# Optimization experiments

Measured on AMD Instinct MI355X. Metric: run time of the kernel, lower is better.

## Reference

```python
import math
import jax
import jax.numpy as jnp
from jax import lax

D_MODEL = 2048
BATCH = 8
SEQ = 2048
DEPTH = 2

GRID_W = 64
CTX_LEN = 256
EPS = 1e-6
N_SUB = 3
N_MOD = 3 * N_SUB
D_FF = 5632
MIX_WIDTH = D_MODEL
S5_WIDTH = D_MODEL // 2
S5_GROUP = 16
S5_GROUPS = S5_WIDTH // S5_GROUP
S5_STATE = 64
NA_HEADS = 8
NA_HEAD_DIM = 128
NA_WIDTH = NA_HEADS * NA_HEAD_DIM
NA_KH_MAX = 8
NA_KW = 16
EVEN_IN = S5_WIDTH + 3 * NA_WIDTH
HY_WIDTH = D_MODEL // 2
HY_ORDER = 2
HY_SHORT = 3
HY_BANDS = 16
HY_EMB = 1 + 2 * HY_BANDS
HY_HIDDEN = 64
HY_N_MID = 2
HY_DECAY_TARGET = 1e-2
HY_FAST_PCT = 0.3
HY_SLOW_PCT = 1.5
HY_FILTER_STD = 0.007
SSD_INNER = D_MODEL // 2
SSD_HEAD_DIM = 64
SSD_HEADS = SSD_INNER // SSD_HEAD_DIM
SSD_GROUPS = 4
SSD_STATE = 128
SSD_CONV = 3
SSD_CHUNK = 128
SSD_BC = SSD_GROUPS * SSD_STATE
SSD_XBC = SSD_INNER + 2 * SSD_BC
ODD_IN = 3 * HY_WIDTH + SSD_INNER + SSD_XBC + 2 * SSD_HEADS
F32 = jnp.float32


def _rmsnorm(x, g):
    xf = x.astype(F32)
    y = xf * lax.rsqrt(jnp.mean(xf * xf, axis=-1, keepdims=True) + EPS)
    return (y * g.astype(F32)).astype(x.dtype)


def _pre(h, g, m, i):
    return _rmsnorm(h, g) * (1 + m[:, 3 * i + 1]) + m[:, 3 * i]


def _swiglu(h, wg, wu, wd):
    return (jax.nn.silu(h @ wg) * (h @ wu)) @ wd


def _dwconv(u, w, b):
    k = w.shape[0]
    y = lax.conv_general_dilated(u, w[:, None, :].astype(u.dtype), (1,), [(k // 2, k // 2)],
                                 dimension_numbers=('NWC', 'WIO', 'NWC'),
                                 feature_group_count=u.shape[-1])
    return y + b.astype(u.dtype)


def _lin_combine(left, right):
    a_l, b_l = left
    a_r, b_r = right
    return a_l * a_r, a_r * b_l + b_r


def _s5_discretize(a_re, a_im, log_dt, b_re, b_im):
    lam = lax.complex(a_re.astype(F32), a_im.astype(F32))
    dt = jnp.exp(log_dt.astype(F32))[:, None]
    a_bar = jnp.exp(lam * dt)
    b_bar = ((a_bar - 1.0) / lam)[..., None] * lax.complex(b_re.astype(F32), b_im.astype(F32))
    return a_bar, b_bar


def _s5_scan(u, a_bar, b_bar, s0, reverse):
    if reverse:
        u = jnp.flip(u, 1)
    bu = jnp.einsum('gph,blgh->blgp', b_bar, u.astype(jnp.complex64))
    if s0 is not None:
        bu = bu.at[:, 0].add(a_bar * s0)
    a = jnp.broadcast_to(a_bar, (1,) + bu.shape[1:])
    _, s = lax.associative_scan(_lin_combine, (a, bu), axis=1)
    final = s[:, -1]
    if reverse:
        s = jnp.flip(s, 1)
    return s, final


def _s5_readout(c_mat, s):
    return jnp.einsum('ghp,blgp->blgh', c_mat, s).real


def _s5_mixer(uc, ul, a_re, a_im, log_dt, b_re, b_im, c_re, c_im, d, glu_w, glu_b, ctx_out):
    def grp(u):
        return u.astype(F32).reshape(u.shape[0], u.shape[1], S5_GROUPS, S5_GROUP)
    uc, ul = grp(uc), grp(ul)
    d = d.astype(F32)
    yl = d * ul
    yc = d * uc if ctx_out else None
    for k, rev in ((0, False), (1, True)):
        a_bar, b_bar = _s5_discretize(a_re[k], a_im[k], log_dt[k], b_re[k], b_im[k])
        c_mat = lax.complex(c_re[k].astype(F32), c_im[k].astype(F32))
        sc, fin = _s5_scan(uc, a_bar, b_bar, None, rev)
        sl, _ = _s5_scan(ul, a_bar, b_bar, fin, rev)
        yl = yl + _s5_readout(c_mat, sl)
        if ctx_out:
            yc = yc + _s5_readout(c_mat, sc)

    def glu(y):
        y = jax.nn.gelu(y.reshape(y.shape[0], y.shape[1], S5_WIDTH))
        return y * jax.nn.sigmoid(y @ glu_w.astype(F32) + glu_b.astype(F32))
    return (glu(yc) if ctx_out else None), glu(yl)


def _split_qkv(p):
    qkv = p[..., S5_WIDTH:].reshape(p.shape[0], p.shape[1], 3, NA_HEADS, NA_HEAD_DIM)
    return qkv[:, :, 0], qkv[:, :, 1], qkv[:, :, 2]


def _na_latent(q, k, v, kc, vc, rpb):
    bsz, length, heads, hd = q.shape
    rows = length // GRID_W
    kh = min(NA_KH_MAX, rows)
    scale = hd ** -0.5
    qg = q.reshape(bsz, rows, GRID_W, heads, hd)
    kg = k.reshape(bsz, rows, GRID_W, heads, hd)
    vg = v.reshape(bsz, rows, GRID_W, heads, hd)
    col = jnp.arange(GRID_W)
    cs = jnp.clip(col - NA_KW // 2, 0, GRID_W - NA_KW)
    col_mask = (col[None, :] >= cs[:, None]) & (col[None, :] < cs[:, None] + NA_KW)
    dc_idx = jnp.clip(col[None, :] - col[:, None] + NA_KW - 1, 0, 2 * NA_KW - 2)
    rpb_c = rpb.astype(F32)[:, :, dc_idx]
    n_loc = kh * GRID_W

    def row_block(r):
        rs = jnp.clip(r - kh // 2, 0, rows - kh)
        qr = lax.dynamic_index_in_dim(qg, r, axis=1, keepdims=False)
        kr = lax.dynamic_slice_in_dim(kg, rs, kh, axis=1)
        vr = lax.dynamic_slice_in_dim(vg, rs, kh, axis=1)
        dr_idx = rs + jnp.arange(kh) - r + NA_KH_MAX - 1
        bias = jnp.transpose(rpb_c[:, dr_idx], (0, 2, 1, 3))
        s_loc = jnp.einsum('bqhd,bjkhd->bhqjk', qr, kr).astype(F32) * scale + bias[None]
        s_loc = jnp.where(col_mask[None, None, :, None, :], s_loc, -jnp.inf)
        s_ctx = jnp.einsum('bqhd,bchd->bhqc', qr, kc).astype(F32) * scale
        p = jax.nn.softmax(jnp.concatenate([s_loc.reshape(bsz, heads, GRID_W, n_loc), s_ctx], -1), axis=-1)
        p_loc = p[..., :n_loc].reshape(bsz, heads, GRID_W, kh, GRID_W).astype(v.dtype)
        p_ctx = p[..., n_loc:].astype(v.dtype)
        return (jnp.einsum('bhqjk,bjkhd->bqhd', p_loc, vr)
                + jnp.einsum('bhqc,bchd->bqhd', p_ctx, vc))

    out = lax.map(row_block, jnp.arange(rows))
    return jnp.transpose(out, (1, 0, 2, 3, 4)).reshape(bsz, length, heads * hd)


def _attend_dense(q, k, v):
    s = jnp.einsum('bqhd,bkhd->bhqk', q, k).astype(F32) * q.shape[-1] ** -0.5
    p = jax.nn.softmax(s, axis=-1).astype(v.dtype)
    return jnp.einsum('bhqk,bkhd->bqhd', p, v).reshape(q.shape[0], q.shape[1], -1)


def _even_mixer(hc, hl, w_in, w_out, s5_params, rpb, ctx_out):
    pc = hc @ w_in
    pl = hl @ w_in
    s5_c, s5_l = _s5_mixer(pc[..., :S5_WIDTH], pl[..., :S5_WIDTH], *s5_params, ctx_out)
    qc, kc, vc = _split_qkv(pc)
    ql, kl, vl = _split_qkv(pl)
    yl = jnp.concatenate([s5_l, _na_latent(ql, kl, vl, kc, vc, rpb)], axis=-1) @ w_out
    if not ctx_out:
        return None, yl
    yc = jnp.concatenate([s5_c, _attend_dense(qc, kc, vc)], axis=-1) @ w_out
    return yc, yl


def _hyena_filters(length, w_in, b_in, w_mid, b_mid, w_out, freq):
    t = jnp.linspace(0.0, 1.0, length, dtype=F32)[:, None]
    w = 2.0 * math.pi * jnp.arange(length, dtype=F32)[:, None] / length
    f = jnp.linspace(1e-4, HY_BANDS - 1, HY_BANDS, dtype=F32)[None, :]
    z = jnp.concatenate([t, jnp.cos(f * w), -jnp.sin(f * w)], axis=-1)
    freq = freq.astype(F32)
    h = jnp.sin(freq * (z @ w_in.astype(F32) + b_in.astype(F32)))
    for i in range(HY_N_MID):
        h = jnp.sin(freq * (h @ w_mid[i].astype(F32) + b_mid[i].astype(F32)))
    h = (h @ w_out.astype(F32)).reshape(length, HY_ORDER, 2, HY_WIDTH)
    max_decay = math.log(HY_DECAY_TARGET) / HY_FAST_PCT
    min_decay = math.log(HY_DECAY_TARGET) / HY_SLOW_PCT
    deltas = jnp.abs(jnp.linspace(min_decay, max_decay, HY_WIDTH, dtype=F32))
    decay = jnp.exp(-t * deltas[None, :])
    return h * decay[:, None, None, :]


def _bidir_fftconv(u, h_fwd, h_bwd, bias):
    length, ch = h_fwd.shape
    n = 2 * length
    k = jnp.concatenate([h_fwd, jnp.zeros((1, ch), F32), jnp.flip(h_bwd[1:], 0)], axis=0)
    uf = jnp.fft.rfft(u.astype(F32), n=n, axis=1)
    kf = jnp.fft.rfft(k, n=n, axis=0)
    y = jnp.fft.irfft(uf * kf[None], n=n, axis=1)[:, :length]
    return y + u.astype(F32) * bias.astype(F32)


def _hyena(p, short_w, short_b, w_in, b_in, w_mid, b_mid, w_out, freq, fbias):
    x1, x2, v = jnp.split(_dwconv(p, short_w, short_b).astype(F32), 3, axis=-1)
    h = _hyena_filters(p.shape[1], w_in, b_in, w_mid, b_mid, w_out, freq)
    z = x1 * _bidir_fftconv(v, h[:, 0, 0], h[:, 0, 1], fbias[0])
    return x2 * _bidir_fftconv(z, h[:, 1, 0], h[:, 1, 1], fbias[1])


def _ssd_chunked(x, dt, a, b, c, s0, with_output):
    bsz, length = x.shape[:2]
    q = min(SSD_CHUNK, length)
    nc = length // q
    e = SSD_HEADS // SSD_GROUPS
    xdt = (x * dt[..., None]).reshape(bsz, nc, q, SSD_GROUPS, e, SSD_HEAD_DIM)
    cum = jnp.cumsum((dt * a).reshape(bsz, nc, q, SSD_GROUPS, e), axis=2)
    bq = b.reshape(bsz, nc, q, SSD_GROUPS, SSD_STATE)
    xdt_w = xdt * jnp.exp(cum[:, :, -1:] - cum)[..., None]
    states = jnp.einsum('bcsgn,bcsgep->bcgepn', bq, xdt_w)
    chunk_decay = jnp.exp(cum[:, :, -1])
    if s0 is None:
        s0 = jnp.zeros((bsz, SSD_GROUPS, e, SSD_HEAD_DIM, SSD_STATE), F32)

    def step(s, inp):
        st, dec = inp
        return s * dec[..., None, None] + st, s
    s_final, s_prev = lax.scan(step, s0, (jnp.moveaxis(states, 1, 0), jnp.moveaxis(chunk_decay, 1, 0)))
    if not with_output:
        return None, s_final
    cq = c.reshape(bsz, nc, q, SSD_GROUPS, SSD_STATE)
    seg = cum[:, :, :, None] - cum[:, :, None, :]
    tri = jnp.tril(jnp.ones((q, q), bool))[None, None, :, :, None, None]
    lmat = jnp.exp(jnp.where(tri, seg, -jnp.inf))
    cb = jnp.einsum('bclgn,bcsgn->bclsg', cq, bq)
    y_diag = jnp.einsum('bclsge,bcsgep->bclgep', cb[..., None] * lmat, xdt)
# ... rest of the reference not shown
```

## Files before the change

### kernel.hip

```cpp
#include <hip/hip_runtime.h>
#include <cstdio>
#include <cstdint>
#define REP_CODE -1
namespace pg8 {
#define PG8_LAS __attribute__((address_space(3)))
typedef unsigned short bf16_t;
typedef short bf16x8 __attribute__((ext_vector_type(8)));
typedef float f32x4 __attribute__((ext_vector_type(4)));
typedef unsigned u32x4 __attribute__((ext_vector_type(4)));
constexpr int BM = 256, BK = 64, HALF = 128, HTB = HALF * BK * 2  , STAGE_BYTES = 8 * HTB, NXCD = 8, WGM = 8;

__host__ __device__ __forceinline__ int lds_byte(int r, int c) { const int st = (r >> 4) * 2 + (c >> 5), rr = r & 15, cc = c & 31, ob = rr * 64 + cc * 2; return st * 1024 + (ob ^ (((ob >> 9) & 1) << 5)); }
__host__ __device__ __forceinline__ void stage_rc(int b, int& R, int& C) { const int st = b / 1024, sb = b % 1024, swz = sb ^ (((sb >> 9) & 1) << 5); R = (st >> 1) * 16 + swz / 64; C = (st & 1) * 32 + (swz % 64) / 2; }
__host__ __device__ __forceinline__ int perm32(int rho) { const int n = rho >> 4, i = rho & 15; return 8 * (i >> 2) + 4 * n + (i & 3); }

struct Unit { int pm, pn, kq; };
struct Gemm { const bf16_t* A; const bf16_t* Bt; int M, N, K; int ld = 0; int kcb = 0; };


struct StaticOrder {
    int nM, nN, nwg, G, c;
    __host__ __device__ void init(int M, int N, int G_, int c_) { nM = M / BM; nN = N / BM; nwg = nM * nN; G = G_; c = c_; }
    __host__ __device__ bool next(int i, Unit& u) const {
        const long L = (long)i * G + c; if (L >= nwg) return false;
// ... 68 lines not shown
#pragma unroll
                for (int m = 0; m < 4; ++m) { const int row = row0 + ai * HALF + m * 16; float h[8]; hrow(acc, ai, m, rs[row], cg0, cg1, cu0, cu1, h);
                    bf16_t* rowp = O + (size_t)row * ldc + col0;
                    u32x4 w; w.x = cvt_pk_bf16(h[0], h[1]); w.y = cvt_pk_bf16(h[2], h[3]); w.z = cvt_pk_bf16(h[4], h[5]); w.w = cvt_pk_bf16(h[6], h[7]);
                    *(u32x4*)rowp = w; }
        }
    }
};
struct EpiResid {
    static constexpr bool PERM = false, AFTER_DRAIN = false;
    const float* baseL; const float* baseC; float* out; const float* modv; int gidx; float scale;
    __device__ __forceinline__ void operator()(const f32x4 (&acc)[2][2][4][2], const Unit& u, int wr, int wc, int fr, int fq) const {
        const int pm = u.pm, r = pm < 64 ? (pm >> 3) : 8;
        const float* gv = modv + (size_t)r * 18432 + gidx * 2048;
        const float* base = pm < 64 ? baseL + (size_t)pm * 256 * 2048 : baseC + (size_t)(pm - 64) * 256 * 2048;
        float* o = out + (size_t)pm * 256 * 2048;
        const int rowl = wr * 64 + fr, col0 = u.pn * BM + wc * 32 + 4 * fq;
        f32x4 gvv[2][2];
#pragma unroll
        for (int bj = 0; bj < 2; ++bj)
#pragma unroll
            for (int n = 0; n < 2; ++n) gvv[bj][n] = *(const f32x4*)(gv + col0 + bj * HALF + n * 16) * scale;
#pragma unroll
        for (int ai = 0; ai < 2; ++ai)
#pragma unroll
            for (int m = 0; m < 4; ++m) { const size_t off = (size_t)(rowl + ai * HALF + m * 16) * 2048 + col0;
#pragma unroll
                for (int bj = 0; bj < 2; ++bj)
#pragma unroll
                    for (int n = 0; n < 2; ++n) { const f32x4 bs = *(const f32x4*)(base + off + bj * HALF + n * 16); *(f32x4*)(o + off + bj * HALF + n * 16) = bs + gvv[bj][n] * acc[ai][bj][m][n]; }
                asm volatile("" ::: "memory"); }
    }
};
struct EpiPlain {
    static constexpr bool PERM = true, AFTER_DRAIN = false;
    bf16_t* O; int ldc; float* DT;
    __device__ __forceinline__ void operator()(const f32x4 (&acc)[2][2][4][2], const Unit& u, int wr, int wc, int fr, int fq) const {
        const int row0 = u.pm * BM + wr * 64 + fr;
        if (u.pn * BM >= ldc) {
            if (DT != nullptr && wc == 0) {
#pragma unroll
                for (int ai = 0; ai < 2; ++ai)
#pragma unroll
                    for (int m = 0; m < 4; ++m) { float* rowp = DT + (size_t)(row0 + ai * HALF + m * 16) * 32 + 8 * fq;
                        *(f32x4*)(rowp) = acc[ai][0][m][0]; *(f32x4*)(rowp + 4) = acc[ai][0][m][1]; }
            }
            return;
        }
        const int col0 = u.pn * BM + wc * 32 + 8 * fq;
#pragma unroll
        for (int ai = 0; ai < 2; ++ai)
#pragma unroll
            for (int m = 0; m < 4; ++m) { bf16_t* rowp = O + (size_t)(row0 + ai * HALF + m * 16) * ldc + col0;
#pragma unroll
                for (int bj = 0; bj < 2; ++bj) { const f32x4 v0 = acc[ai][bj][m][0], v1 = acc[ai][bj][m][1];
                    u32x4 w; w.x = cvt_pk_bf16(v0[0], v0[1]); w.y = cvt_pk_bf16(v0[2], v0[3]); w.z = cvt_pk_bf16(v1[0], v1[1]); w.w = cvt_pk_bf16(v1[2], v1[3]);
                    *(u32x4*)(rowp + bj * HALF) = w; } }
    }
};
struct EpiPlainI8 {
    static constexpr bool PERM = true, AFTER_DRAIN = false;
    bf16_t* O; int ldc; float* DT; const float* rs; const float* cs;
    __device__ __forceinline__ void operator()(const f32x4 (&acc)[2][2][4][2], const Unit& u, int wr, int wc, int fr, int fq) const {
        const int row0 = u.pm * BM + wr * 64 + fr, col0 = u.pn * BM + wc * 32 + 8 * fq;
        if (u.pn * BM >= ldc) {
            if (DT != nullptr && wc == 0) { const f32x4 c0 = *(const f32x4*)(cs + col0), c1 = *(const f32x4*)(cs + col0 + 4);
#pragma unroll
                for (int ai = 0; ai < 2; ++ai)
#pragma unroll
                    for (int m = 0; m < 4; ++m) { const int row = row0 + ai * HALF + m * 16; const float r = rs[row]; float* rowp = DT + (size_t)row * 32 + 8 * fq; f32x4 o0, o1;
#pragma unroll
                        for (int j = 0; j < 4; ++j) { o0[j] = (float)__float_as_int(acc[ai][0][m][0][j]) * (r * c0[j]); o1[j] = (float)__float_as_int(acc[ai][0][m][1][j]) * (r * c1[j]); }
                        *(f32x4*)(rowp) = o0; *(f32x4*)(rowp + 4) = o1; }
            }
            return;
        }
        f32x4 cv[2][2];
#pragma unroll
        for (int bj = 0; bj < 2; ++bj) { cv[bj][0] = *(const f32x4*)(cs + col0 + bj * HALF); cv[bj][1] = *(const f32x4*)(cs + col0 + bj * HALF + 4); }
#pragma unroll
        for (int ai = 0; ai < 2; ++ai)
#pragma unroll
            for (int m = 0; m < 4; ++m) { const int row = row0 + ai * HALF + m * 16; const float r = rs[row]; bf16_t* rowp = O + (size_t)row * ldc + col0;
#pragma unroll
                for (int bj = 0; bj < 2; ++bj) { float v[8];
#pragma unroll
                    for (int j = 0; j < 4; ++j) { v[j] = (float)__float_as_int(acc[ai][bj][m][0][j]) * (r * cv[bj][0][j]); v[4 + j] = (float)__float_as_int(acc[ai][bj][m][1][j]) * (r * cv[bj][1][j]); }
                    u32x4 w; w.x = cvt_pk_bf16(v[0], v[1]); w.y = cvt_pk_bf16(v[2], v[3]); w.z = cvt_pk_bf16(v[4], v[5]); w.w = cvt_pk_bf16(v[6], v[7]);
                    *(u32x4*)(rowp + bj * HALF) = w; } }
    }
};
struct EpiResidPart {
    static constexpr bool PERM = false, AFTER_DRAIN = false;
    float* part; const float* modv; int gidx; float scale;
    __device__ __forceinline__ void operator()(const f32x4 (&acc)[2][2][4][2], const Unit& u, int wr, int wc, int fr, int fq) const {
        const float* gv = modv + (size_t)8 * 18432 + gidx * 2048;
        float* o = part + ((size_t)u.kq * 2048 + (size_t)(u.pm - 64) * 256) * 2048;
        const int rowl = wr * 64 + fr, col0 = u.pn * BM + wc * 32 + 4 * fq;
        f32x4 gvv[2][2];
#pragma unroll
        for (int bj = 0; bj < 2; ++bj)
#pragma unroll
            for (int n = 0; n < 2; ++n) gvv[bj][n] = *(const f32x4*)(gv + col0 + bj * HALF + n * 16) * scale;
#pragma unroll
        for (int ai = 0; ai < 2; ++ai)
#pragma unroll
            for (int m = 0; m < 4; ++m) { const size_t off = (size_t)(rowl + ai * HALF + m * 16) * 2048 + col0;
#pragma unroll
                for (int bj = 0; bj < 2; ++bj)
#pragma unroll
                    for (int n = 0; n < 2; ++n) *(f32x4*)(o + off + bj * HALF + n * 16) = gvv[bj][n] * acc[ai][bj][m][n];
                asm volatile("" ::: "memory"); }
    }
};
struct SplitCtxOrder {
    int G, c, ns;
    __device__ bool next(int i, Unit& u) const { const long L = (long)i * G + c; if (L >= 64 * ns) return false; u.kq = (int)(L % ns); const int q = (int)(L / ns); u.pn = q & 7; u.pm = 64 + (q >> 3); return true; }
    __device__ __forceinline__ void a_ready(const Unit&) const {}
    __device__ __forceinline__ void done(const Unit&) const {}
};
struct OddInOrder {
    StaticOrder S; int G, c;
    __device__ void init(int G_, int c_) { S.init(16384, 6400, G_, c_); G = G_; c = c_; }
    __device__ bool next(int i, Unit& u) const { const long L = (long)i * G + c; if (L < 1600) return S.next(i, u); const int l2 = (int)(L - 1600); if (l2 >= 72) return false; u.pm = 64 + (l2 & 7); u.pn = 16 + (l2 >> 3); u.kq = 0; return true; }
    __device__ __forceinline__ void a_ready(const Unit&) const {}
    __device__ __forceinline__ void done(const Unit&) const {}
};
struct EpiGlu {
    static constexpr bool PERM = true, AFTER_DRAIN = false;
    const bf16_t* G; const float* bias; bf16_t* O;
    __device__ __forceinline__ void operator()(const f32x4 (&acc)[2][2][4][2], const Unit& u, int wr, int wc, int fr, int fq) const {
        const int row0 = u.pm * BM + wr * 64 + fr, col0 = u.pn * BM + wc * 32 + 8 * fq;
#pragma unroll
        for (int ai = 0; ai < 2; ++ai)
#pragma unroll
            for (int m = 0; m < 4; ++m) { const size_t row = (size_t)(row0 + ai * HALF + m * 16);
#pragma unroll
                for (int bj = 0; bj < 2; ++bj) { const int c = col0 + bj * HALF;
                    const u32x4 gw = *(const u32x4*)(G + row * 1024 + c);
                    const f32x4 b0 = *(const f32x4*)(bias + c), b1 = *(const f32x4*)(bias + c + 4);
                    const f32x4 v0 = acc[ai][bj][m][0] + b0, v1 = acc[ai][bj][m][1] + b1;
                    float o[8];
#pragma unroll
                    for (int j = 0; j < 4; ++j) { const unsigned gq = gw[j]; const float ga = __uint_as_float(gq << 16), gb = __uint_as_float(gq & 0xffff0000u);
                        const float sa = (j < 2) ? v0[2 * j] : v1[2 * j - 4], sb = (j < 2) ? v0[2 * j + 1] : v1[2 * j - 3];
                        o[2 * j] = ga * fast_sigmoid(sa); o[2 * j + 1] = gb * fast_sigmoid(sb); }
                    u32x4 w; w.x = cvt_pk_bf16(o[0], o[1]); w.y = cvt_pk_bf16(o[2], o[3]); w.z = cvt_pk_bf16(o[4], o[5]); w.w = cvt_pk_bf16(o[6], o[7]);
                    *(u32x4*)(O + row * 2048 + c) = w; } }
    }
};
typedef int i32x4 __attribute__((ext_vector_type(4)));
template <bool I8> __device__ __forceinline__ f32x4 mma_step(bf16x8 b, bf16x8 a, f32x4 c) {
#if defined(I8_VIA_BF16)
    if constexpr (I8) { const i32x4 bi = __builtin_bit_cast(i32x4, b), ai = __builtin_bit_cast(i32x4, a); const i32x4 ci = __builtin_bit_cast(i32x4, c); f32x4 r = (f32x4){(float)ci[0], (float)ci[1], (float)ci[2], (float)ci[3]};
#pragma unroll
        for (int h = 0; h < 2; ++h) { bf16x8 bb, aa;
#pragma unroll
            for (int j = 0; j < 8; ++j) { const int wb = bi[2 * h + (j >> 2)], wa = ai[2 * h + (j >> 2)]; const float fb = (float)((wb << (24 - 8 * (j & 3))) >> 24), fa = (float)((wa << (24 - 8 * (j & 3))) >> 24);
                bb[j] = (short)(__float_as_uint(fb) >> 16); aa[j] = (short)(__float_as_uint(fa) >> 16); }
            r = __builtin_amdgcn_mfma_f32_16x16x32_bf16(bb, aa, r, 0, 0, 0); }
        return __builtin_bit_cast(f32x4, (i32x4){(int)r[0], (int)r[1], (int)r[2], (int)r[3]}); }
#endif
    if constexpr (I8) return __builtin_bit_cast(f32x4, __builtin_amdgcn_mfma_i32_16x16x64_i8(__builtin_bit_cast(i32x4, b), __builtin_bit_cast(i32x4, a), __builtin_bit_cast(i32x4, c), 0, 0, 0));
    else return __builtin_amdgcn_mfma_f32_16x16x32_bf16(b, a, c, 0, 0, 0);
}
typedef int i32x8 __attribute__((ext_vector_type(8)));
// ... 887 lines not shown
}
__device__ __forceinline__ void hyena_prep_phase(Frame& F) {
    const bf16* P1 = (const bf16*)(F.ws + WS_BIG); const float* sw = F.in[I_HYSW]; const float* sb = F.in[I_HYSB]; const int lane = F.lane;
    LAS unsigned* tile = (LAS unsigned*)(F.lds + F.wave * 16384);
    LAS float* wl = (LAS float*)(F.lds + F.wave * 16384 + 9216);
    for (int item = F.gw; item < 3 * 16 * NB * 32; item += F.ngw) {
        const int tb = item & 31, b = (item >> 5) & 7, cbk = (item >> 8) & 15, part = item >> 12;
        const int col0 = part * 1024 + cbk * 64, t0 = tb * 64;
        wl[lane] = sw[col0 + lane]; wl[64 + lane] = sw[3072 + col0 + lane]; wl[128 + lane] = sw[6144 + col0 + lane]; wl[192 + lane] = sb[col0 + lane];
        const bf16* base = P1 + (size_t)(b * SEQ) * ODD_LD + col0 + 8 * (lane & 7);
#pragma unroll
        for (int i = 0; i < 9; ++i) { const int tl = (lane >> 3) + 8 * i, t = t0 - 1 + tl;
            if (tl < 66) { v4u v = (v4u){0u, 0u, 0u, 0u}; if (t >= 0 && t < SEQ) v = *(const v4u*)(base + (size_t)t * ODD_LD);
                LAS unsigned* tp = tile + tl * 33 + 4 * (lane & 7); tp[0] = v.x; tp[1] = v.y; tp[2] = v.z; tp[3] = v.w; } }
        asm volatile("s_waitcnt lgkmcnt(0)" ::: "memory");
        bf16* dst = (bf16*)(F.ws + (part == 0 ? WS_X1C : part == 1 ? WS_X2C : WS_VC)) + ((size_t)(cbk * 64) * NB + b) * SEQ + t0 + lane;
#pragma unroll 4
        for (int cp = 0; cp < 32; ++cp) { const unsigned a = tile[lane * 33 + cp], m = tile[(lane + 1) * 33 + cp], n = tile[(lane + 2) * 33 + cp];
            const float y0 = wl[2 * cp] * bf2f(a & 0xffffu) + wl[64 + 2 * cp] * bf2f(m & 0xffffu) + wl[128 + 2 * cp] * bf2f(n & 0xffffu) + wl[192 + 2 * cp];
            const float y1 = wl[2 * cp + 1] * bf2f(a >> 16) + wl[64 + 2 * cp + 1] * bf2f(m >> 16) + wl[128 + 2 * cp + 1] * bf2f(n >> 16) + wl[192 + 2 * cp + 1];
            dst[(size_t)(2 * cp) * NB * SEQ] = (bf16)f2bf(y0); dst[(size_t)(2 * cp + 1) * NB * SEQ] = (bf16)f2bf(y1); }
        asm volatile("s_waitcnt lgkmcnt(0)" ::: "memory");
    }
}
__device__ __forceinline__ void hyena_conv_phase(Frame& F, int order) {
    LAS float* kf = (LAS float*)F.lds; LAS float* ub = kf + 4096;
    const float* FILT = (const float*)(F.ws + WS_FILT); const bf16* U = (const bf16*)(F.ws + (order == 0 ? WS_VC : WS_ZC)); const bf16* GT = (const bf16*)(F.ws + (order == 0 ? WS_X1C : WS_X2C));
    bf16* ZC = (bf16*)(F.ws + WS_ZC); bf16* MIX = (bf16*)(F.ws + WS_MIX);
    for (int c = blockIdx.x; c < 1024; c += F.G) {
        __syncthreads();
        for (int i = F.tid; i < 4096; i += 512) kf[i] = i < 4095 ? FILT[(size_t)(order * 1024 + c) * 4096 + i] : 0.f;
        for (int i = F.tid; i < NB * SEQ; i += 512) ub[i] = bf2f(U[(size_t)c * NB * SEQ + i]);
        __syncthreads();
        float acc[4][8];
#pragma unroll
        for (int i = 0; i < 4; ++i)
#pragma unroll
            for (int b = 0; b < 8; ++b) acc[i][b] = 0.f;
        const LAS float* kp = kf + F.tid + 2047;
#pragma unroll 2
        for (int s = 0; s < SEQ; ++s) {
            float u8[8];
#pragma unroll
            for (int b = 0; b < 8; ++b) u8[b] = ub[b * SEQ + s];
#pragma unroll
            for (int i = 0; i < 4; ++i) { const float kv = kp[512 * i - s];
#pragma unroll
                for (int b = 0; b < 8; ++b) acc[i][b] += kv * u8[b]; } }
        const float fb = F.in[I_HYFBIAS][order * 1024 + c];
#pragma unroll
        for (int i = 0; i < 4; ++i) { const int t = F.tid + 512 * i;
#pragma unroll
            for (int b = 0; b < 8; ++b) { const float gt = bf2f(GT[((size_t)c * NB + b) * SEQ + t]); const float v = gt * (acc[i][b] + ub[b * SEQ + t] * fb);
                if (order == 0) ZC[((size_t)c * NB + b) * SEQ + t] = (bf16)f2bf(v); else MIX[((size_t)b * SEQ + t) * DM + c] = (bf16)f2bf(v); } }
    }
    __syncthreads();
}

constexpr int HY_CPY = 16384, HY_CPYS = 8224, HY_UB = HY_CPY + 8 * HY_CPYS, HY_UBS = 4112;
__device__ __forceinline__ void hyena_mfma_phase(Frame& F, int order) {
    LAS unsigned char* L = F.lds; LAS float* kf = (LAS float*)L;
    const float* FILT = (const float*)(F.ws + WS_FILT); const bf16* U = (const bf16*)(F.ws + (order == 0 ? WS_VC : WS_ZC)); const bf16* GT = (const bf16*)(F.ws + (order == 0 ? WS_X1C : WS_X2C));
    bf16* OUT = (bf16*)(F.ws + (order == 0 ? WS_ZC : WS_X1C));
    const int lane = F.lane, w = F.wave, i = lane & 15, gq = lane >> 4, tid = F.tid;
    f32x4 kfr[2]; v4u ubr[4];
    int c = blockIdx.x;
    if (c < 1024) {
#pragma unroll
        for (int q = 0; q < 2; ++q) kfr[q] = *(const f32x4*)(FILT + (size_t)(order * 1024 + c) * 4096 + 4 * (tid + 512 * q));
#pragma unroll
        for (int q = 0; q < 4; ++q) { const int qq = tid + 512 * q; ubr[q] = *(const v4u*)(U + ((size_t)c * NB + (qq >> 8)) * SEQ + (qq & 255) * 8); } }
    for (; c < 1024; c += F.G) {
        __syncthreads();
#pragma unroll
        for (int q = 0; q < 2; ++q) { f32x4 v = kfr[q]; if (tid + 512 * q == 1023) v.w = 0.f; *(LAS f32x4*)(kf + 4 * (tid + 512 * q)) = v; }
#pragma unroll
        for (int q = 0; q < 4; ++q) { const int qq = tid + 512 * q; *(LAS v4u*)(L + HY_UB + (qq >> 8) * HY_UBS + (qq & 255) * 16) = ubr[q]; }
        { const int cn = c + F.G; if (cn < 1024) {
#pragma unroll
            for (int q = 0; q < 2; ++q) kfr[q] = *(const f32x4*)(FILT + (size_t)(order * 1024 + cn) * 4096 + 4 * (tid + 512 * q));
#pragma unroll
            for (int q = 0; q < 4; ++q) { const int qq = tid + 512 * q; ubr[q] = *(const v4u*)(U + ((size_t)cn * NB + (qq >> 8)) * SEQ + (qq & 255) * 8); } } }
        __syncthreads();
        for (int q = tid; q < 8 * 512; q += 512) { const int a = q >> 9, y8 = q & 511; unsigned o[4];
#pragma unroll
            for (int j = 0; j < 4; ++j) { const int x0 = 8 * y8 + a + 2 * j, x1 = x0 + 1; const float v0 = x0 <= 4094 ? kf[4094 - x0] : 0.f, v1 = x1 <= 4094 ? kf[4094 - x1] : 0.f; o[j] = pk2(v0, v1); }
            *(LAS v4u*)(L + HY_CPY + a * HY_CPYS + y8 * 16) = (v4u){o[0], o[1], o[2], o[3]}; }
        __syncthreads();
        v2u gg[16];
        if (i < 8) {
#pragma unroll
            for (int j = 0; j < 16; ++j) gg[j] = *(const v2u*)(GT + ((size_t)c * NB + i) * SEQ + 256 * w + 16 * j + 4 * gq); }
        f32x4 acc[16];
        for (int rep_ = 0; rep_ < (REP_CODE == 2011 ? 2 : 1); ++rep_) {
#pragma unroll
        for (int j = 0; j < 16; ++j) { acc[j] = (f32x4){0.f, 0.f, 0.f, 0.f}; asm volatile("" : "+v"(acc[j])); }
        const int a = (7 - i) & 7, ybase = 2040 + 8 * gq - 8 * (i >> 3) - 256 * w;
        const LAS unsigned char* ap = L + HY_CPY + a * HY_CPYS + 2 * ybase;
        const LAS unsigned char* bp = L + HY_UB + (i & 7) * HY_UBS + 16 * gq;
        bf16x8v fr[16];
#pragma unroll
        for (int dd = 0; dd < 16; ++dd) fr[(dd + 1) & 15] = *(const LAS bf16x8v*)(ap + 32 * (dd - 15));
        for (int ks0 = 0; ks0 < 64; ks0 += 8) {
#pragma unroll
            for (int kk = 0; kk < 8; ++kk) { const int ks = ks0 + kk;
                fr[(2 * kk + 15) & 15] = *(const LAS bf16x8v*)(ap + 32 * (2 * ks - 1)); fr[(2 * kk) & 15] = *(const LAS bf16x8v*)(ap + 32 * (2 * ks));
                const bf16x8v bfr = *(const LAS bf16x8v*)(bp + 64 * ks);
#pragma unroll
                for (int j = 0; j < 16; ++j) acc[j] = __builtin_amdgcn_mfma_f32_16x16x32_bf16(fr[(2 * kk - j + 16) & 15], bfr, acc[j], 0, 0, 0); }
        }
        }
        if (i < 8) { const float fb = F.in[I_HYFBIAS][order * 1024 + c];
#pragma unroll
            for (int j = 0; j < 16; ++j) { const int t = 256 * w + 16 * j + 4 * gq; const v2u uu = *(const LAS v2u*)(L + HY_UB + i * HY_UBS + 2 * t);
                const float o0 = bf2f(gg[j].x & 0xffffu) * (acc[j][0] + bf2f(uu.x & 0xffffu) * fb), o1 = bf2f(gg[j].x >> 16) * (acc[j][1] + bf2f(uu.x >> 16) * fb);
                const float o2 = bf2f(gg[j].y & 0xffffu) * (acc[j][2] + bf2f(uu.y & 0xffffu) * fb), o3 = bf2f(gg[j].y >> 16) * (acc[j][3] + bf2f(uu.y >> 16) * fb);
                *(v2u*)(OUT + ((size_t)c * NB + i) * SEQ + t) = (v2u){pk2(o0, o1), pk2(o2, o3)}; } }
    }
    __syncthreads();
}
__device__ __forceinline__ void hyena_untranspose_phase(Frame& F) {
    const bf16* YC = (const bf16*)(F.ws + WS_X1C); bf16* MIX = (bf16*)(F.ws + WS_MIX); const int lane = F.lane;
    LAS float* tile = (LAS float*)(F.lds + F.wave * 16640);
    for (int item = F.gw; item < 16 * NB * 32; item += F.ngw) {
        const int tb = item & 31, b = (item >> 5) & 7, cbk = item >> 8;
        const bf16* src = YC + ((size_t)(cbk * 64) * NB + b) * SEQ + tb * 64 + lane;
        for (int cc = 0; cc < 64; ++cc) tile[cc * 65 + lane] = bf2f(src[(size_t)cc * NB * SEQ]);
        asm volatile("s_waitcnt lgkmcnt(0)" ::: "memory");
        bf16* dst = MIX + (size_t)(b * SEQ + tb * 64) * DM + cbk * 64 + lane;
        for (int tl = 0; tl < 64; ++tl) dst[(size_t)tl * DM] = (bf16)f2bf(tile[lane * 65 + tl]);
        asm volatile("s_waitcnt lgkmcnt(0)" ::: "memory");
    }
}

__device__ __forceinline__ void dt_exact_phase(Frame& F) {
    const float* XSp = (const float*)(F.ws + WS_XS); const float* g = F.in[I_NORMG] + (1 * 3 + 1) * DM; const float* MV = (const float*)(F.ws + WS_MODV) + (size_t)1 * 9 * NMODC; float* DT = (float*)(F.ws + WS_DT);
    const float* W = F.in[I_ODWIN];
    for (int row = F.gw; row < MT; row += F.ngw) {
        const float* xr = XSp + (size_t)row * DM; const int r = row < ML ? row / SEQ : 8;
        const float* sh = MV + (size_t)r * NMODC + 3 * DM; const float* sc = sh + DM;
        f32x4 v[8]; float s = 0.f;
#pragma unroll
        for (int j = 0; j < 8; ++j) { v[j] = *(const f32x4*)(xr + 4 * (F.lane + 64 * j)); s += (v[j].x * v[j].x + v[j].y * v[j].y) + (v[j].z * v[j].z + v[j].w * v[j].w); }
        const float rstd = 1.0f / sqrtf(wave_sum(s) * (1.0f / DM) + EPS);
#pragma unroll
        for (int j = 0; j < 8; ++j) { const int c = 4 * (F.lane + 64 * j); const f32x4 gg = *(const f32x4*)(g + c), ss = *(const f32x4*)(sc + c), hh = *(const f32x4*)(sh + c); v[j] = (v[j] * rstd * gg) * (ss + 1.0f) + hh; }
        for (int o = 0; o < 32; ++o) { float a = 0.f;
#pragma unroll
            for (int j = 0; j < 8; ++j) { const int c = 4 * (F.lane + 64 * j); a += v[j].x * W[(size_t)c * ODD_IN + 6144 + o] + v[j].y * W[(size_t)(c + 1) * ODD_IN + 6144 + o] + v[j].z * W[(size_t)(c + 2) * ODD_IN + 6144 + o] + v[j].w * W[(size_t)(c + 3) * ODD_IN + 6144 + o]; }
            a = wave_sum(a); if (F.lane == 0) DT[(size_t)row * 32 + o] = a; }
    }
}
#define XB_TMO      128
#define XB_XCNT(j)  (256  + 64 * (j))
#define XB_XSUB(j)  (1280 + 64 * (j))
#define XB_XGEN(j)  (2304 + 64 * (j))
#define XB_TOP      3328
#define XB_TOPGEN   3392
#define XCD_BAR_WORDS 3456
#define XB_SPIN_CAP (1u << 18)

__device__ __forceinline__ unsigned xb_ld(unsigned* p)              { return __hip_atomic_load(p, __ATOMIC_RELAXED, __HIP_MEMORY_SCOPE_AGENT); }
__device__ __forceinline__ unsigned xb_add(unsigned* p, unsigned v) { return __hip_atomic_fetch_add(p, v, __ATOMIC_RELAXED, __HIP_MEMORY_SCOPE_AGENT); }
__device__ __forceinline__ unsigned xb_xcc_id() { return (unsigned)__builtin_amdgcn_s_getreg((3 << 11) | 20) & 0xFu; }
#define XB_SPIN(cond, bar) do { unsigned _sp = 0; while (cond) { __builtin_amdgcn_s_sleep(1); \
    if ((++_sp & 255u) == 0u) { if (xb_ld(&(bar)[XB_TMO])) break; if (_sp > XB_SPIN_CAP) { atomicAdd(&(bar)[XB_TMO], 1u); break; } } } } while (0)

struct XcdBarrier {
    unsigned* bar; unsigned x;
    volatile LAS unsigned* st;
};

__device__ __forceinline__ XcdBarrier xcd_barrier_post(unsigned* bar, volatile LAS unsigned* st) {
    XcdBarrier b; b.bar = bar; b.x = xb_xcc_id(); b.st = st;
    if (threadIdx.x == 0) (void)xb_add(&bar[XB_XCNT(b.x)], 1u);
    return b;
}
__device__ __forceinline__ void xcd_barrier_complete(unsigned* bar, unsigned x, unsigned& nloc, unsigned& nx) {
    const unsigned G = gridDim.x * gridDim.y * gridDim.z;
    unsigned sum, cnt, mine, sp = 0u;
    for (;;) {
        sum = 0u; cnt = 0u; mine = 0u;
#pragma unroll
        for (unsigned j = 0; j < 16; ++j) { const unsigned c = xb_ld(&bar[XB_XCNT(j)]); sum += c; cnt += (c > 0u) ? 1u : 0u; mine = (j == x) ? c : mine; }
        if (sum == G) break;
        __builtin_amdgcn_s_sleep(1);
        if ((++sp & 255u) == 0u) { if (xb_ld(&bar[XB_TMO])) break; if (sp > XB_SPIN_CAP) { atomicAdd(&bar[XB_TMO], 1u); break; } }
    }
    nloc = mine > 0u ? mine : 1u; nx = cnt > 0u ? cnt : 1u;
}

__device__ __forceinline__ void xcd_barrier(const XcdBarrier& b) {
    asm volatile("s_waitcnt vmcnt(0)" ::: "memory");
    __syncthreads();
// ... 5 lines not shown
        const unsigned old = xb_add(&bar[XB_XSUB(b.x)], 1u);
        const unsigned gen = old / nloc;
        if (old + 1u == (gen + 1u) * nloc) {
            __builtin_amdgcn_fence(__ATOMIC_RELEASE, "agent");
            asm volatile("s_waitcnt vmcnt(0)" ::: "memory");
            const unsigned og = xb_add(&bar[XB_TOP], 1u);
            const unsigned tg = og / nx;
            if (og + 1u == (tg + 1u) * nx) xb_add(&bar[XB_TOPGEN], 1u);
            else XB_SPIN(xb_ld(&bar[XB_TOPGEN]) == tg, bar);
            __builtin_amdgcn_fence(__ATOMIC_ACQUIRE, "agent");
            xb_add(&bar[XB_XGEN(b.x)], 1u);
            asm volatile("s_waitcnt vmcnt(0)" ::: "memory");
        } else {
            XB_SPIN(xb_ld(&bar[XB_XGEN(b.x)]) == gen, bar);
            __builtin_amdgcn_fence(__ATOMIC_ACQUIRE, "agent");
            asm volatile("s_waitcnt vmcnt(0)" ::: "memory");
        }
    }
    __syncthreads();
}

#ifndef MK_ONE_LAUNCH
#define MK_ONE_LAUNCH 1
#endif
#ifndef RUN_MASK
#define RUN_MASK 0xFFFFFFFFu
#endif
constexpr int NPH = 29;
#define REPS(code) (((code) == REP_CODE) ? 2 : 1)
#define REPEAT(code, ...) do { for (int _r = 0; _r < REPS(code); ++_r) { __VA_ARGS__; if (_r + 1 < REPS(code)) __syncthreads(); } } while (0)
__global__ void __launch_bounds__(NWAVES * 64, 2) mega_fwd(Args args) {
    extern __shared__ __attribute__((aligned(16))) unsigned char lds_raw[];
    Frame F;
    F.lds = (LAS unsigned char*)lds_raw; F.in = args.in; F.out = args.out; F.ws = args.ws;
    F.tid = threadIdx.x; F.lane = F.tid & 63; F.wave = __builtin_amdgcn_readfirstlane(F.tid >> 6); F.G = gridDim.x;
    F.gw = blockIdx.x * NWAVES + F.wave; F.ngw = F.G * NWAVES;
    volatile LAS unsigned* MISC = (volatile LAS unsigned*)(F.lds + MISC_OFF);
    for (int u = F.tid; u < (LDS_BYTES - LDSCTL_OFF) / 4; u += NWAVES * 64) ((LAS unsigned*)(F.lds + LDSCTL_OFF))[u] = 0u;
    __syncthreads();
    unsigned* ctl = (unsigned*)(args.ws + WS_CTL);
    if (F.tid == 0) { const unsigned x = xb_xcc_id() & 7u; MISC[16] = x; MISC[17] = __hip_atomic_fetch_add(ctl + CW_XRANK + 64 * x, 1u, __ATOMIC_RELAXED, __HIP_MEMORY_SCOPE_AGENT); }
    __syncthreads();
    F.xcd = __builtin_amdgcn_readfirstlane((int)MISC[16]); F.xrank = __builtin_amdgcn_readfirstlane((int)MISC[17]);
    XcdBarrier bar; bar.bar = ctl + CW_BAR; bar.x = 0; bar.st = nullptr;
    const int lo = args.ph_lo, hi = args.ph_hi;
    if (hi - lo > 1) bar = xcd_barrier_post(ctl + CW_BAR, MISC + 8);
#define IN(k) (lo <= (k) && (k) < hi)
#define SEAM(k) do { if ((k) + 1 < hi) { xcd_barrier(bar); if (REP_CODE == 9999) xcd_barrier(bar); } } while (0)
    unsigned char* ws = args.ws;
    bf16* H = (bf16*)(ws + WS_H); bf16* BIG = (bf16*)(ws + WS_BIG); bf16* MIX = (bf16*)(ws + WS_MIX); float* XS = (float*)(ws + WS_XS);
    const float* MV0 = (const float*)(ws + WS_MODV); const float* MV1 = MV0 + (size_t)9 * NMODC;
    LAS unsigned char* ring = F.lds; bf16* XS16 = (bf16*)(ws + WS_XS16);

#define GEMM_GATEUP(lab, Mrows) do { pg8::Gemm g{H, (const bf16*)(ws + WS_WGU + (size_t)(lab) * SZ_WGU8), (Mrows), 2 * DFF, DM / 2}; pg8::StaticOrder S; S.init((Mrows), 2 * DFF, F.G, (int)blockIdx.x); \
        pg8::EpiSwigluI8 E{BIG, DFF, (const float*)(ws + WS_RS), (const float*)(ws + WS_CS) + (size_t)(lab) * 2 * DFF}; pg8::gemm_phase<pg8::EpiSwigluI8, pg8::StaticOrder, true, true, true>(ring, g, S, E); } while (0)
#if F8_DOWN
#define GEMM_DOWN(lab, Mrows, bL, bC, mv, gi, sc) do { pg8::Gemm g{BIG, (const bf16*)(ws + WS_WD + (size_t)(lab) * SZ_WD), ML, DM, DFF / 2}; pg8::StaticOrder S; S.init(ML, DM, F.G, (int)blockIdx.x); \
        pg8::EpiResid E{(bL), (bC), XS, (mv), (gi), (sc) * (1.0f / 8192.0f)}; pg8::gemm_phase<pg8::EpiResid, pg8::StaticOrder, true, true, false, true>(ring, g, S, E); \
        if ((Mrows) > ML) { __syncthreads(); pg8::Gemm g2{BIG, (const bf16*)(ws + WS_WD + (size_t)(lab) * SZ_WD), MT, DM, DFF / 4, DFF / 2, DFF / 2}; pg8::SplitCtxOrder S2{F.G, (int)blockIdx.x, 2}; \
            pg8::EpiResidPart E2{(float*)(ws + WS_PART), (mv), (gi), (sc) * (1.0f / 8192.0f)}; pg8::gemm_phase<pg8::EpiResidPart, pg8::SplitCtxOrder, true, true, false, true>(ring, g2, S2, E2); } } while (0)
#else
#define GEMM_DOWN(lab, Mrows, bL, bC, mv, gi, sc) do { const int m1_ = SPLIT_CTX ? ML : (Mrows); pg8::Gemm g{BIG, (const bf16*)(ws + WS_WD + (size_t)(lab) * SZ_WD), m1_, DM, DFF}; pg8::StaticOrder S; S.init(m1_, DM, F.G, (int)blockIdx.x); \
        pg8::EpiResid E{(bL), (bC), XS, (mv), (gi), (sc)}; pg8::gemm_phase<pg8::EpiResid, pg8::StaticOrder, true, true>(ring, g, S, E); \
        if (SPLIT_CTX && (Mrows) > ML) { __syncthreads(); pg8::Gemm g2{BIG, (const bf16*)(ws + WS_WD + (size_t)(lab) * SZ_WD), MT, DM, DFF / 4, DFF, (DFF / 4) * 2}; pg8::SplitCtxOrder S2{F.G, (int)blockIdx.x, 4}; \
            pg8::EpiResidPart E2{(float*)(ws + WS_PART), (mv), (gi), (sc)}; pg8::gemm_phase<pg8::EpiResidPart, pg8::SplitCtxOrder, true, true>(ring, g2, S2, E2); } } while (0)
#endif

#ifdef ONLY_PH
#define PH(k, ...) if ((k) == ONLY_PH && lo <= (k) && (k) < hi) { __VA_ARGS__; SEAM(k); }
#else
#define PH(k, ...) if (lo <= (k) && (k) < hi) { __VA_ARGS__; SEAM(k); }
#endif
    PH(0, { REPEAT(0, p0_prologue(F)); REPEAT(1000, s5_prep_items(F)); })
    PH(1, { p1_modred(F); REPEAT(1006, p1_filter_proj(F)); REPEAT(1005, p1_quant_weights(F)); })
    PH(2, REPEAT(2, prenorm8_phase(F, F.in[I_X], F.in[I_CTX], MT, 0, 0, true)))
    PH(3, REPEAT(3, GEMM_GATEUP(0, MT)))
    PH(4, GEMM_DOWN(0, MT, F.in[I_X], F.in[I_CTX], MV0, 2, 0.5f))
#if I8_EV
    PH(5, prenorm8_phase(F, XS, XS + (size_t)ML * DM, MT, 0, 1, false, SPLIT_CTX))
#else
    PH(5, prenorm_phase(F, XS, XS + (size_t)ML * DM, MT, 0, 1, SPLIT_CTX))
#endif
#if I8_EV
    PH(6, { pg8::Gemm g{H, (const bf16*)(ws + WS_WEVIN), MT, EVEN_IN, DM / 2}; pg8::StaticOrder S; S.init(MT, EVEN_IN, F.G, (int)blockIdx.x);
            pg8::EpiPlainI8 E{BIG, EVEN_LD, nullptr, (const float*)(ws + WS_RS), (const float*)(ws + WS_CS2)}; pg8::gemm_phase<pg8::EpiPlainI8, pg8::StaticOrder, true, true, true>(ring, g, S, E); })
#else
    PH(6, { pg8::Gemm g{H, (const bf16*)(ws + WS_WEVIN), MT, EVEN_IN, DM}; pg8::StaticOrder S; S.init(MT, EVEN_IN, F.G, (int)blockIdx.x);
            pg8::EpiPlain E{BIG, EVEN_LD, nullptr}; pg8::gemm_phase<pg8::EpiPlain, pg8::StaticOrder, true, true>(ring, g, S, E); })
#endif
    PH(7, { REPEAT(70, s5_statein_phase(F)); REPEAT(71, vt_transpose_phase(F)); })
    PH(8, { s5_chain_phase(F); REPEAT(81, na_mfma_phase(F)); })
    PH(9, REPEAT(9, s5_out_phase(F)))
    PH(10, { pg8::Gemm g{(const bf16*)(ws + WS_G), (const bf16*)(ws + WS_WGLU), MT, 1024, 1024}; pg8::StaticOrder S; S.init(MT, 1024, F.G, (int)blockIdx.x);
            pg8::EpiGlu E{(const bf16*)(ws + WS_G), F.in[I_GLUB], MIX}; pg8::gemm_phase<pg8::EpiGlu, pg8::StaticOrder, true, true>(ring, g, S, E); })
    PH(11, { pg8::Gemm g{MIX, (const bf16*)(ws + WS_WEVOUT), MT, DM, DM}; pg8::StaticOrder S; S.init(MT, DM, F.G, (int)blockIdx.x);
            pg8::EpiResid E{XS, XS + (size_t)ML * DM, XS, MV0, 5, 1.0f}; pg8::gemm_phase<pg8::EpiResid, pg8::StaticOrder, true, true>(ring, g, S, E); })
    PH(12, prenorm8_phase(F, XS, XS + (size_t)ML * DM, MT, 0, 2))
    PH(13, GEMM_GATEUP(1, MT))
    PH(14, GEMM_DOWN(1, MT, XS, XS + (size_t)ML * DM, MV0, 8, 0.5f))
    PH(15, prenorm8_phase(F, XS, XS + (size_t)ML * DM, MT, 1, 0, false, SPLIT_CTX))
    PH(16, GEMM_GATEUP(2, MT))
    PH(17, GEMM_DOWN(2, MT, XS, XS + (size_t)ML * DM, MV1, 2, 0.5f))
#if I8_OD
    PH(18, prenorm8_phase(F, XS, XS + (size_t)ML * DM, MT, 1, 1, false, SPLIT_CTX))
#else
    PH(18, prenorm_phase(F, XS, XS + (size_t)ML * DM, MT, 1, 1, SPLIT_CTX))
#endif
#if I8_OD
    PH(19, { pg8::Gemm g{H, (const bf16*)(ws + WS_WODIN), MT, ODD_INP, DM / 2}; pg8::OddInOrder S; S.init(F.G, (int)blockIdx.x);
            pg8::EpiPlainI8 E{BIG, ODD_LD, (float*)(ws + WS_DT), (const float*)(ws + WS_RS), (const float*)(ws + WS_CS2) + EVEN_IN}; pg8::gemm_phase<pg8::EpiPlainI8, pg8::OddInOrder, true, true, true>(ring, g, S, E); })
#else
    PH(19, { pg8::Gemm g{H, (const bf16*)(ws + WS_WODIN), MT, ODD_INP, DM}; pg8::OddInOrder S; S.init(F.G, (int)blockIdx.x);
            pg8::EpiPlain E{BIG, ODD_LD, (float*)(ws + WS_DT)}; pg8::gemm_phase<pg8::EpiPlain, pg8::OddInOrder, true, true>(ring, g, S, E); })
#endif
#ifdef DT_EXACT_PROBE
    PH(20, { dt_exact_phase(F); REPEAT(190, hyena_prep_phase(F)); REPEAT(191, ssd_prep_phase(F)); })
#else
    PH(20, { REPEAT(190, hyena_prep_phase(F)); REPEAT(191, ssd_prep_phase(F)); })
#endif
    PH(21, { REPEAT(200, ssd_mfma_phase(F)); REPEAT(201, hyena_mfma_phase(F, 0)); })
    PH(22, { REPEAT(210, hyena_mfma_phase(F, 1)); REPEAT(211, ssd_out_phase(F)); })
    PH(23, hyena_untranspose_phase(F))
    PH(24, { pg8::Gemm g{MIX, (const bf16*)(ws + WS_WODOUT), ML, DM, DM}; pg8::StaticOrder S; S.init(ML, DM, F.G, (int)blockIdx.x);
            pg8::EpiResid E{XS, XS + (size_t)ML * DM, XS, MV1, 5, 1.0f}; pg8::gemm_phase<pg8::EpiResid, pg8::StaticOrder, true, true>(ring, g, S, E); })
    PH(25, prenorm8_phase(F, XS, XS + (size_t)ML * DM, ML, 1, 2))
    PH(26, REPEAT(24, GEMM_GATEUP(3, ML)))
    PH(27, GEMM_DOWN(3, ML, XS, XS + (size_t)ML * DM, MV1, 8, 0.5f))
    PH(28, final_norm_phase(F))
#undef PH
#undef IN
#undef SEAM
}

extern "C" void kernel_launch(void* const* d_in, const int* in_sizes, int n_in, void* d_out, int out_size, void* d_ws, size_t ws_size, hipStream_t stream) {
    static int grid = 0;
    if (grid == 0) {
        if (n_in != N_IN || out_size != ML * DM || ws_size < WS_END) { fprintf(stderr, "kernel_launch: unexpected shapes: n_in %d out %d ws %zu (need %zu)\n", n_in, out_size, ws_size, (size_t)WS_END); grid = -1; return; }
        int dev = 0, cus = 0, per_cu = 0;
        if (hipGetDevice(&dev) != hipSuccess || hipDeviceGetAttribute(&cus, hipDeviceAttributeMultiprocessorCount, dev) != hipSuccess) { grid = -1; return; }
        if (hipFuncSetAttribute((const void*)mega_fwd, hipFuncAttributeMaxDynamicSharedMemorySize, LDS_BYTES) != hipSuccess) { fprintf(stderr, "kernel_launch: hipFuncSetAttribute failed\n"); grid = -1; return; }
        if (hipOccupancyMaxActiveBlocksPerMultiprocessor(&per_cu, (const void*)mega_fwd, NWAVES * 64, LDS_BYTES) != hipSuccess || per_cu < 1) fprintf(stderr, "kernel_launch: occupancy query reports %d\n", per_cu);
        (void)hipGetLastError();
        grid = cus;
    }
    if (grid < 0) return;
    (void)in_sizes;
    if (hipMemsetAsync((char*)d_ws + WS_CTL, 0, CTL_ZERO_BYTES, stream) != hipSuccess) return;
    Args a{};
    for (int i = 0; i < N_IN; ++i) a.in[i] = (const float*)d_in[i];
    a.out = (float*)d_out; a.ws = (unsigned char*)d_ws;
#if MK_ONE_LAUNCH
    a.ph_lo = 0; a.ph_hi = NPH;
    hipLaunchKernelGGL(mega_fwd, dim3(grid), dim3(NWAVES * 64), LDS_BYTES, stream, a);
#else
    for (int p = 0; p < NPH; ++p) { a.ph_lo = p; a.ph_hi = p + 1; hipLaunchKernelGGL(mega_fwd, dim3(grid), dim3(NWAVES * 64), LDS_BYTES, stream, a); }
#endif
}
```

Before: 5.222 ms.

## Compute V projection transposed in GEMM epilogue, dropping separate transpose phase

```diff
diff --git a/kernel.hip b/kernel.hip
--- a/kernel.hip
+++ b/kernel.hip
@@ -174,6 +174,27 @@
         for (int ai = 0; ai < 2; ++ai)
 #pragma unroll
             for (int m = 0; m < 4; ++m) { const int row = row0 + ai * HALF + m * 16; const float r = rs[row]; bf16_t* rowp = O + (size_t)row * ldc + col0;
+#pragma unroll
+                for (int bj = 0; bj < 2; ++bj) { float v[8];
+#pragma unroll
+                    for (int j = 0; j < 4; ++j) { v[j] = (float)__float_as_int(acc[ai][bj][m][0][j]) * (r * cv[bj][0][j]); v[4 + j] = (float)__float_as_int(acc[ai][bj][m][1][j]) * (r * cv[bj][1][j]); }
+                    u32x4 w; w.x = cvt_pk_bf16(v[0], v[1]); w.y = cvt_pk_bf16(v[2], v[3]); w.z = cvt_pk_bf16(v[4], v[5]); w.w = cvt_pk_bf16(v[6], v[7]);
+                    *(u32x4*)(rowp + bj * HALF) = w; } }
+    }
+};
+struct EpiVT8 {
+    static constexpr bool PERM = true, AFTER_DRAIN = false;
+    bf16_t* VT; const float* rs; const float* cs;
+    __device__ __forceinline__ void operator()(const f32x4 (&acc)[2][2][4][2], const Unit& u, int wr, int wc, int fr, int fq) const {
+        const int row0 = u.pm * BM + wr * 64 + fr, col0 = u.pn * BM + wc * 32 + 8 * fq;
+        const int b = u.pn < 64 ? (u.pn >> 3) : (u.pn - 64), tokb = (u.pn < 64 ? (u.pn & 7) * 256 : 2048) + wc * 32 + 8 * fq;
+        f32x4 cv[2][2];
+#pragma unroll
+        for (int bj = 0; bj < 2; ++bj) { cv[bj][0] = *(const f32x4*)(rs + col0 + bj * HALF); cv[bj][1] = *(const f32x4*)(rs + col0 + bj * HALF + 4); }
+#pragma unroll
+        for (int ai = 0; ai < 2; ++ai)
+#pragma unroll
+            for (int m = 0; m < 4; ++m) { const int row = row0 + ai * HALF + m * 16; const float r = cs[row]; bf16_t* rowp = VT + (size_t)((b * 8 + (row >> 7)) * 128 + (row & 127)) * 2304 + tokb;
 #pragma unroll
                 for (int bj = 0; bj < 2; ++bj) { float v[8];
 #pragma unroll
@@ -1227,6 +1248,7 @@
 #pragma unroll
             for (int q = 0; q < 4; ++q) { const int qq = tid + 512 * q; ubr[q] = *(const v4u*)(U + ((size_t)cn * NB + (qq >> 8)) * SEQ + (qq & 255) * 8); } } }
         __syncthreads();
+        for (int rep2_ = 0; rep2_ < (REP_CODE == 2012 ? 2 : 1); ++rep2_)
         for (int q = tid; q < 8 * 512; q += 512) { const int a = q >> 9, y8 = q & 511; unsigned o[4];
 #pragma unroll
             for (int j = 0; j < 4; ++j) { const int x0 = 8 * y8 + a + 2 * j, x1 = x0 + 1; const float v0 = x0 <= 4094 ? kf[4094 - x0] : 0.f, v1 = x1 <= 4094 ? kf[4094 - x1] : 0.f; o[j] = pk2(v0, v1); }
@@ -1255,6 +1277,7 @@
                 for (int j = 0; j < 16; ++j) acc[j] = __builtin_amdgcn_mfma_f32_16x16x32_bf16(fr[(2 * kk - j + 16) & 15], bfr, acc[j], 0, 0, 0); }
         }
         }
+        for (int rep3_ = 0; rep3_ < (REP_CODE == 2013 ? 2 : 1); ++rep3_)
         if (i < 8) { const float fb = F.in[I_HYFBIAS][order * 1024 + c];
 #pragma unroll
             for (int j = 0; j < 16; ++j) { const int t = 256 * w + 16 * j + 4 * gq; const v2u uu = *(const LAS v2u*)(L + HY_UB + i * HY_UBS + 2 * t);
@@ -1426,13 +1449,15 @@
     PH(5, prenorm_phase(F, XS, XS + (size_t)ML * DM, MT, 0, 1, SPLIT_CTX))
 #endif
 #if I8_EV
-    PH(6, { pg8::Gemm g{H, (const bf16*)(ws + WS_WEVIN), MT, EVEN_IN, DM / 2}; pg8::StaticOrder S; S.init(MT, EVEN_IN, F.G, (int)blockIdx.x);
-            pg8::EpiPlainI8 E{BIG, EVEN_LD, nullptr, (const float*)(ws + WS_RS), (const float*)(ws + WS_CS2)}; pg8::gemm_phase<pg8::EpiPlainI8, pg8::StaticOrder, true, true, true>(ring, g, S, E); })
+    PH(6, { { pg8::Gemm g{H, (const bf16*)(ws + WS_WEVIN), MT, 3072, DM / 2}; pg8::StaticOrder S; S.init(MT, 3072, F.G, (int)blockIdx.x);
+              pg8::EpiPlainI8 E{BIG, EVEN_LD, nullptr, (const float*)(ws + WS_RS), (const float*)(ws + WS_CS2)}; pg8::gemm_phase<pg8::EpiPlainI8, pg8::StaticOrder, true, true, true>(ring, g, S, E); }
+            { pg8::Gemm g{(const bf16*)(ws + WS_WEVIN + (size_t)3072 * DM), H, 1024, MT, DM / 2}; pg8::StaticOrder S; S.init(1024, MT, F.G, F.G - 1 - (int)blockIdx.x);
+              pg8::EpiVT8 E{(bf16*)(ws + WS_VT), (const float*)(ws + WS_RS), (const float*)(ws + WS_CS2) + 3072}; pg8::gemm_phase<pg8::EpiVT8, pg8::StaticOrder, true, true, true>(ring, g, S, E); } })
 #else
     PH(6, { pg8::Gemm g{H, (const bf16*)(ws + WS_WEVIN), MT, EVEN_IN, DM}; pg8::StaticOrder S; S.init(MT, EVEN_IN, F.G, (int)blockIdx.x);
             pg8::EpiPlain E{BIG, EVEN_LD, nullptr}; pg8::gemm_phase<pg8::EpiPlain, pg8::StaticOrder, true, true>(ring, g, S, E); })
 #endif
-    PH(7, { REPEAT(70, s5_statein_phase(F)); REPEAT(71, vt_transpose_phase(F)); })
+    PH(7, { REPEAT(70, s5_statein_phase(F)); if (!I8_EV) vt_transpose_phase(F); })
     PH(8, { s5_chain_phase(F); REPEAT(81, na_mfma_phase(F)); })
     PH(9, REPEAT(9, s5_out_phase(F)))
     PH(10, { pg8::Gemm g{(const bf16*)(ws + WS_G), (const bf16*)(ws + WS_WGLU), MT, 1024, 1024}; pg8::StaticOrder S; S.init(MT, 1024, F.G, (int)blockIdx.x);
```

Measured after the change: 5.219 ms. Within noise of the previous version (-0.1%).
